# Optimization experiments

Measured on AMD Instinct MI355X. Metric: run time of the kernel, lower is better.

Reference implementation:

```python
import math
import jax
import jax.numpy as jnp
from jax import lax

D_MODEL = 1024
BATCH = 4
SEQ = 8192
DEPTH = 2

GRID_W = 64
CTX_LEN = 256

RW_HEADS = 6
RW_HEAD_DIM = 64
RW_WIDTH = 384
RW_DECAY_LORA = 64
RW_AAA_LORA = 64
RW_GATE_LORA = 128
RW_GN_EPS = 64e-5

S5_GROUPS = 16
S5_GROUP_CH = 16
S5_WIDTH = 256
S5_STATE = 64
S5_DT_MIN = 1e-3
S5_DT_MAX = 1e-1

ML_HEADS = 4
ML_HEAD_DIM = 96
ML_WIDTH = 384
ML_CHUNK = 64
ML_EPS = 1e-5

D_FF = 2816
N_BRANCH = 3
N_MOD = 9
LN_EPS = 1e-5
DEEPNORM_ALPHA = (2.0 * DEPTH) ** 0.25
DEEPNORM_BETA = (8.0 * DEPTH) ** -0.25

CONV_COLS = 3 * RW_WIDTH + 2 * ML_WIDTH
IN_SPLITS = (CONV_COLS, ML_WIDTH, ML_WIDTH, 4 * ML_HEADS, S5_WIDTH, RW_DECAY_LORA, RW_AAA_LORA, RW_GATE_LORA, N_BRANCH * D_MODEL)
IN_WIDTH = CONV_COLS + 2 * ML_WIDTH + 4 * ML_HEADS + S5_WIDTH + RW_DECAY_LORA + RW_AAA_LORA + RW_GATE_LORA + N_BRANCH * D_MODEL


def _split(z, sizes):
    parts, start = [], 0
    for s in sizes:
        parts.append(z[..., start:start + s])
        start += s
    return parts


def _standardize(x, eps):
    xf = x.astype(jnp.float32)
    xc = xf - jnp.mean(xf, axis=-1, keepdims=True)
    return xc * lax.rsqrt(jnp.mean(xc * xc, axis=-1, keepdims=True) + eps)


def _post_norm(x, delta, g, b):
    y = _standardize(DEEPNORM_ALPHA * x + delta, LN_EPS) * g.astype(jnp.float32) + b.astype(jnp.float32)
    return y.astype(x.dtype)


def _modulation(cvec, w, b):
    m = jnp.dot(jax.nn.silu(cvec), w) + b
    return jnp.split(m[..., None, :], N_MOD, axis=-1)


def _swiglu(u, wg, wu, wd):
    return jnp.dot(jax.nn.silu(jnp.dot(u, wg)) * jnp.dot(u, wu), wd)


def _ffn_half(x, shift, scale, gate, wg, wu, wd, g, b):
    u = x * (1.0 + scale) + shift
    return _post_norm(x, 0.5 * gate * _swiglu(u, wg, wu, wd), g, b)


def _conv_grid(z, w):
    b, l, ch = z.shape
    rows = l // GRID_W
    y = lax.conv_general_dilated(z.reshape(b, rows, GRID_W, ch), w[:, :, None, :].astype(z.dtype),
                                 window_strides=(1, 1), padding='SAME',
                                 dimension_numbers=('NHWC', 'HWIO', 'NHWC'), feature_group_count=ch)
    return y.reshape(b, l, ch)


def _conv_seq(z, w):
    wr = w[1].astype(z.dtype)
    zp = jnp.pad(z, ((0, 0), (1, 1), (0, 0)))
    return zp[:, :-2] * wr[0] + zp[:, 1:-1] * wr[1] + zp[:, 2:] * wr[2]


def _rwkv7_scan(r, w, k, v, kk, a, s0, reverse):
    def step(s, inp):
        r_t, w_t, k_t, v_t, kk_t, a_t = inp
        sa = jnp.einsum('bhvk,bhk->bhv', s, kk_t)
        s = s * w_t[:, :, None, :] - sa[..., None] * (kk_t * a_t)[:, :, None, :] + v_t[..., None] * k_t[:, :, None, :]
        return s, jnp.einsum('bhvk,bhk->bhv', s, r_t)
    xs = tuple(jnp.moveaxis(t, 1, 0) for t in (r, w, k, v, kk, a))
    s_fin, ys = lax.scan(step, s0, xs, reverse=reverse)
    return jnp.moveaxis(ys, 0, 1), s_fin


def _rwkv7_branch(r, k, v, w_dn, a_dn, g_dn, p, init):
    b, l, _ = r.shape
    f32 = jnp.float32
    hd = lambda t: t.astype(f32).reshape(b, l, RW_HEADS, RW_HEAD_DIM)
    rh, vh = hd(r), hd(v)
    kk = hd(k * p['rw_k_k'])
    kk = kk * lax.rsqrt(jnp.maximum(jnp.sum(kk * kk, axis=-1, keepdims=True), 1e-24))
    g = jnp.dot(jax.nn.sigmoid(g_dn), p['rw_g_up'])
    r_k = p['rw_r_k'].astype(f32)
    y_sum, bonus, finals = None, None, []
    for d, rev in enumerate((False, True)):
        w_log = -jax.nn.softplus(-(p['rw_w0'][d] + jnp.dot(jnp.tanh(w_dn), p['rw_w_up'][d]))) - 0.5
        decay = jnp.exp(-jnp.exp(w_log.astype(f32)))
        a = jax.nn.sigmoid(p['rw_a0'][d] + jnp.dot(a_dn, p['rw_a_up'][d]))
        k_d = hd(k * (1.0 + (a - 1.0) * p['rw_k_a']))
        s0 = jnp.zeros((b, RW_HEADS, RW_HEAD_DIM, RW_HEAD_DIM), f32) if init is None else init[d]
        y_d, s_d = _rwkv7_scan(rh, hd(decay), k_d, vh, kk, hd(a), s0, rev)
        bonus_d = jnp.sum(rh * k_d * r_k, axis=-1, keepdims=True) * vh
        y_sum = y_d if y_sum is None else y_sum + y_d
        bonus = bonus_d if bonus is None else bonus + bonus_d
        finals.append(s_d)
    y = _standardize(y_sum, RW_GN_EPS).reshape(b, l, RW_WIDTH) * p['rw_gn_g'].astype(f32) + p['rw_gn_b'].astype(f32)
    y = (y + bonus.reshape(b, l, RW_WIDTH)) * g
    return y.astype(r.dtype), finals


def _diag_combine(e1, e2):
    a1, b1 = e1
    a2, b2 = e2
    return a1 * a2, a2 * b1 + b2


def _s5_direction(ug, a_re, a_im, log_dt, b_re, b_im, c_re, c_im, x0, reverse):
    f32 = jnp.float32
    lam = lax.complex(jnp.minimum(a_re.astype(f32), -1e-4), a_im.astype(f32))
    a_bar = jnp.exp(lam * jnp.exp(log_dt.astype(f32))[:, None])
    b_bar = ((a_bar - 1.0) / lam)[..., None] * lax.complex(b_re.astype(f32), b_im.astype(f32))
    bu = jnp.einsum('blgh,gnh->blgn', ug.astype(jnp.complex64), b_bar)
    if reverse:
        bu = bu[:, ::-1]
    if x0 is not None:
        bu = bu.at[:, 0].add(a_bar * x0)
    a_seq = jnp.broadcast_to(a_bar, (1,) + bu.shape[1:])
    _, xs = lax.associative_scan(_diag_combine, (a_seq, bu), axis=1)
    y = jnp.einsum('blgn,ghn->blgh', xs, lax.complex(c_re.astype(f32), c_im.astype(f32))).real
    if reverse:
        y = y[:, ::-1]
    return y, xs[:, -1]


def _s5_branch(u, p, init):
    b, l, _ = u.shape
    f32 = jnp.float32
    ug = u.astype(f32).reshape(b, l, S5_GROUPS, S5_GROUP_CH)
    y = ug * p['s5_d'].astype(f32).reshape(S5_GROUPS, S5_GROUP_CH)
    finals = []
    for d, rev in enumerate((False, True)):
        y_d, x_d = _s5_direction(ug, p['s5_a_re'][d], p['s5_a_im'][d], p['s5_log_dt'][d],
                                 p['s5_b_re'][d], p['s5_b_im'][d], p['s5_c_re'][d], p['s5_c_im'][d],
                                 None if init is None else init[d], rev)
        y = y + y_d
        finals.append(x_d)
    y = jax.nn.gelu(y.reshape(b, l, S5_WIDTH))
    y = y * jax.nn.sigmoid(jnp.dot(y, p['s5_glu_w'].astype(f32)) + p['s5_glu_b'].astype(f32))
    return y.astype(u.dtype), finals


def _mlstm_direction(q, k, v, ig, fg, state0, reverse):
    if reverse:
        q, k, v, ig, fg = (t[:, ::-1] for t in (q, k, v, ig, fg))
    b, l, h, dh = q.shape
    nc = l // ML_CHUNK

    def chunks(t):
        t = t.reshape((b, nc, ML_CHUNK) + t.shape[2:])
        return jnp.moveaxis(jnp.moveaxis(t, 1, 0), 3, 2)

    lower_tri = jnp.tril(jnp.ones((ML_CHUNK, ML_CHUNK), dtype=bool))

    def step(carry, inp):
        c_prev, n_prev, m_prev = carry
        qc, kc, vc, ic, fc = inp
        bcum = jnp.cumsum(fc, axis=-1)
        logd = jnp.where(lower_tri, bcum[..., :, None] - bcum[..., None, :] + ic[..., None, :], -jnp.inf)
        log_inter = bcum + m_prev[..., None]
        m = jnp.maximum(log_inter, jnp.max(logd, axis=-1))
        inter = jnp.exp(log_inter - m)
        s = jnp.einsum('bhjd,bhsd->bhjs', qc, kc) * jnp.exp(logd - m[..., None])
        num = inter[..., None] * jnp.einsum('bhvk,bhjk->bhjv', c_prev, qc) + jnp.einsum('bhjs,bhsv->bhjv', s, vc)
        den = inter * jnp.einsum('bhk,bhjk->bhj', n_prev, qc) + jnp.sum(s, axis=-1)
        hc = num / jnp.maximum(jnp.abs(den), jnp.exp(-m))[..., None]
        b_last = bcum[..., -1]
        log_w = b_last[..., None] - bcum + ic
        m_new = jnp.maximum(b_last + m_prev, jnp.max(log_w, axis=-1))
        wgt = jnp.exp(log_w - m_new[..., None])
        dec = jnp.exp(b_last + m_prev - m_new)
        c_new = dec[..., None, None] * c_prev + jnp.einsum('bhs,bhsv,bhsk->bhvk', wgt, vc, kc)
        n_new = dec[..., None] * n_prev + jnp.einsum('bhs,bhsk->bhk', wgt, kc)
        return (c_new, n_new, m_new), hc

    state, hs = lax.scan(step, state0, tuple(chunks(t) for t in (q, k, v, ig, fg)))
    hs = jnp.moveaxis(jnp.moveaxis(hs, 2, 3), 0, 1).reshape(b, l, h, dh)
    if reverse:
        hs = hs[:, ::-1]
    return hs, state


def _mlstm_branch(q, k, v, o, gl, p, init):
    b, l, _ = q.shape
    f32 = jnp.float32
    hd = lambda t: t.astype(f32).reshape(b, l, ML_HEADS, ML_HEAD_DIM)
    qh = hd(jax.nn.silu(q))
    kh = hd(jax.nn.silu(k)) * (ML_HEAD_DIM ** -0.5)
    vh = hd(v)
    gates = gl.astype(f32).reshape(b, l, 2, 2, ML_HEADS) + p['ml_gate_b'].astype(f32)
    h_sum, finals = None, []
    for d, rev in enumerate((False, True)):
        if init is None:
            s0 = (jnp.zeros((b, ML_HEADS, ML_HEAD_DIM, ML_HEAD_DIM), f32),
                  jnp.zeros((b, ML_HEADS, ML_HEAD_DIM), f32),
                  jnp.zeros((b, ML_HEADS), f32))
        else:
            s0 = init[d]
        h_d, s_d = _mlstm_direction(qh, kh, vh, gates[:, :, d, 0], jax.nn.log_sigmoid(gates[:, :, d, 1]), s0, rev)
# ... rest of the reference not shown
```

## Files before the change

kernel.hip:

```cpp
#include <hip/hip_runtime.h>
#include <hip/hip_cooperative_groups.h>
#include <cstdio>
namespace cg = cooperative_groups;

typedef unsigned short bf16_t;
typedef _Float16 hf;
typedef hf hf4 __attribute__((ext_vector_type(4)));
typedef hf hf8 __attribute__((ext_vector_type(8)));
typedef __attribute__((ext_vector_type(8))) short bf16x8;
typedef __attribute__((ext_vector_type(4))) float f32x4;
typedef unsigned int u32x4 __attribute__((ext_vector_type(4)));

#define M_LAT 32768
#define M_ALL 33792
#define NTHR 256
#define LDS_BYTES 73728
#define ALPHA 1.41421356237f

#define W_GU0 0
#define W_D0 5767168
#define W_GU1 8650752
#define W_D1 14417920
#define W_IN 17301504
#define W_WUP0 23740416
// ... 13 lines not shown
  float* out; float* sctx; float* mod;
  bf16_t* U; bf16_t* Y; bf16_t* W; char* R; unsigned* bar;
};

__device__ __forceinline__ int get_tid() { int t = __builtin_amdgcn_workitem_id_x(); asm volatile("" : "+v"(t)); return t; }
__device__ __forceinline__ bf16_t f2bf(float f) { return __builtin_bit_cast(unsigned short, (_Float16)f); }
__device__ __forceinline__ float bf2f(bf16_t h) { return (float)__builtin_bit_cast(_Float16, h); }
__device__ __forceinline__ float sigmoidf_(float x) { return 1.f / (1.f + __expf(-x)); }
__device__ __forceinline__ float siluf_(float x) { return x / (1.f + __expf(-x)); }
__device__ __forceinline__ float* srow(const P& p, int m) { return m < M_LAT ? p.out + (size_t)m * 1024 : p.sctx + (size_t)(m - M_LAT) * 1024; }
__device__ __forceinline__ const float* modp(const P& p, int l, int m, int k) { int mv = m < M_LAT ? (m >> 13) : 4; return p.mod + (size_t)(l * 5 + mv) * 9216 + k * 1024; }
template <int C> __device__ __forceinline__ float dppf(float x) { return __int_as_float(__builtin_amdgcn_update_dpp(0, __float_as_int(x), C, 0xf, 0xf, false)); }
__device__ __forceinline__ float rowsum16(float x) { x += dppf<0x128>(x); x += dppf<0x124>(x); x += dppf<0x122>(x); x += dppf<0x121>(x); return x; }
__device__ __forceinline__ float wavesum(float x) { for (int o = 32; o > 0; o >>= 1) x += __shfl_xor(x, o); return x; }

template <int NB>
__device__ __forceinline__ void gemm_main_t(const bf16_t* __restrict__ A, int lda, const bf16_t* __restrict__ B, int ldb, int K,
                                          f32x4 (&acc)[4][NB], char* lds) {
  const int tid = get_tid(), lane = tid & 63, wid = tid >> 6, wr = wid >> 1, wc = wid & 1;
  const int fr = lane & 15, fq = lane >> 4;
  const int sr = tid >> 3, skc = tid & 7;
  const bf16_t* ga = A + (size_t)sr * lda + skc * 8;
  const bf16_t* gb = B + (size_t)sr * ldb + skc * 8;
  u32x4 ra0[4], rb0[NB], ra1[4], rb1[NB];
  const int soff = sr * 144 + skc * 16;
  const int nk = K >> 6;
  const int aoff = (wr * 64 + fr) * 144 + fq * 16;
  const int boff = 18432 + (wc * (NB * 16) + fr) * 144 + fq * 16;
#define G_LOAD(RA, RB, kt) { _Pragma("unroll") for (int i = 0; i < 4; ++i) { RA[i] = *(const u32x4*)(ga + (size_t)(i * 32) * lda + (kt) * 64); if (i < NB) RB[i] = *(const u32x4*)(gb + (size_t)(i * 32) * ldb + (kt) * 64); } }
#define G_STORE(RA, RB, buf) { char* d_ = lds + (buf) * 36864 + soff; _Pragma("unroll") for (int i = 0; i < 4; ++i) { *(u32x4*)(d_ + i * 32 * 144) = RA[i]; if (i < NB) *(u32x4*)(d_ + 18432 + i * 32 * 144) = RB[i]; } }
#define G_COMP(buf) { const char* cur = lds + (buf) * 36864; _Pragma("unroll") for (int ks = 0; ks < 2; ++ks) { hf8 af[4], bfr[NB]; \
    _Pragma("unroll") for (int m = 0; m < 4; ++m) af[m] = *(const hf8*)(cur + aoff + m * 16 * 144 + ks * 64); \
    _Pragma("unroll") for (int n = 0; n < NB; ++n) bfr[n] = *(const hf8*)(cur + boff + n * 16 * 144 + ks * 64); \
    _Pragma("unroll") for (int m = 0; m < 4; ++m) _Pragma("unroll") for (int n = 0; n < NB; ++n) acc[m][n] = __builtin_amdgcn_mfma_f32_16x16x32_f16(af[m], bfr[n], acc[m][n], 0, 0, 0); } }
  G_LOAD(ra0, rb0, 0)
  { const int k1 = nk > 1 ? 1 : 0; G_LOAD(ra1, rb1, k1) }
  G_STORE(ra0, rb0, 0)
  __syncthreads();
  for (int kt = 0; kt < nk; kt += 2) {
    { const int k2 = kt + 2 < nk ? kt + 2 : nk - 1; G_LOAD(ra0, rb0, k2) }
    G_COMP(0)
    G_STORE(ra1, rb1, 1)
    __syncthreads();
    { const int k3 = kt + 3 < nk ? kt + 3 : nk - 1; G_LOAD(ra1, rb1, k3) }
    if (kt + 1 < nk) G_COMP(1)
    G_STORE(ra0, rb0, 0)
    __syncthreads();
  }
}
__device__ __forceinline__ void gemm_main(const bf16_t* __restrict__ A, int lda, const bf16_t* __restrict__ B, int ldb, int K, f32x4 (&acc)[4][4], char* lds) {
  gemm_main_t<4>(A, lda, B, ldb, K, acc, lds);
}

__device__ __forceinline__ bool tile_map(int it, int Mt, int Nt, int SN, int& tm, int& tn) {
  const int b = blockIdx.x, xcd = b & 7, li = b >> 3, nloc = gridDim.x >> 3;
  const int T = 8 * SN; const int nsn = Nt / SN; const int nsuper = (Mt >> 3) * nsn;
  const int o = li + it * nloc; const int k = o / T, w = o - k * T;
  const int s = xcd + 8 * k;
  if (s >= nsuper) return false;
  const int sm = s / nsn, sn = s - sm * nsn;
  tm = sm * 8 + (w & 7); tn = sn * SN + (w >> 3);
  return true;
}
#define ZERO_ACC(a) _Pragma("unroll") for (int m_ = 0; m_ < 4; ++m_) _Pragma("unroll") for (int n_ = 0; n_ < 4; ++n_) a[m_][n_] = (f32x4){0.f, 0.f, 0.f, 0.f};
#define EPI_VARS const int tid = get_tid(), lane = tid & 63, wid = tid >> 6, wr = wid >> 1, wc = wid & 1, fr = lane & 15, fq = lane >> 4; (void)wr; (void)wc; (void)fr; (void)fq;
#define EPI_ROW_BEGIN(m0) _Pragma("unroll") for (int m = 0; m < 4; ++m) _Pragma("unroll") for (int j = 0; j < 4; ++j) { const int row = (m0) + wr * 64 + m * 16 + fq * 4 + j; (void)row;
#define EPI_COL_BEGIN(n0) _Pragma("unroll") for (int n = 0; n < 4; ++n) { const int col = (n0) + wc * 64 + n * 16 + fr; const float val = acc[m][n][j]; (void)col; (void)val;
#define EPI_COL_END }
#define EPI_ROW_END }
#define EPI_BEGIN(m0, n0) EPI_ROW_BEGIN(m0) EPI_COL_BEGIN(n0)
#define EPI_END } }

struct Job { const float* src; int K, N; int dst; int mode; };
__device__ __forceinline__ Job get_job(const P& p, int l, int j) {
  Job r; r.mode = 0;
  switch (j) {
    case 0: r.src = p.in[8] + (size_t)(l * 2 + 0) * 1024 * 2816; r.K = 1024; r.N = 2816; r.dst = W_GU0; r.mode = 1; break;
    case 1: r.src = p.in[9] + (size_t)(l * 2 + 0) * 1024 * 2816; r.K = 1024; r.N = 2816; r.dst = W_GU0; r.mode = 2; break;
    case 2: r.src = p.in[10] + (size_t)(l * 2 + 0) * 2816 * 1024; r.K = 2816; r.N = 1024; r.dst = W_D0; break;
    case 3: r.src = p.in[8] + (size_t)(l * 2 + 1) * 1024 * 2816; r.K = 1024; r.N = 2816; r.dst = W_GU1; r.mode = 1; break;
    case 4: r.src = p.in[9] + (size_t)(l * 2 + 1) * 1024 * 2816; r.K = 1024; r.N = 2816; r.dst = W_GU1; r.mode = 2; break;
    case 5: r.src = p.in[10] + (size_t)(l * 2 + 1) * 2816 * 1024; r.K = 2816; r.N = 1024; r.dst = W_D1; break;
    case 6: r.src = p.in[11] + (size_t)l * 1024 * 6288; r.K = 1024; r.N = 6288; r.dst = W_IN; break;
    case 7: r.src = p.in[14] + (size_t)(l * 2 + 0) * 64 * 384; r.K = 64; r.N = 384; r.dst = W_WUP0; break;
    case 8: r.src = p.in[14] + (size_t)(l * 2 + 1) * 64 * 384; r.K = 64; r.N = 384; r.dst = W_WUP1; break;
    case 9: r.src = p.in[16] + (size_t)(l * 2 + 0) * 64 * 384; r.K = 64; r.N = 384; r.dst = W_AUP0; break;
    case 10: r.src = p.in[16] + (size_t)(l * 2 + 1) * 64 * 384; r.K = 64; r.N = 384; r.dst = W_AUP1; break;
    case 11: r.src = p.in[17] + (size_t)l * 128 * 384; r.K = 128; r.N = 384; r.dst = W_GUP; break;
    case 12: r.src = p.in[31] + (size_t)l * 256 * 256; r.K = 256; r.N = 256; r.dst = W_GLU; break;
    case 13: r.src = p.in[35] + (size_t)l * 384 * 1024; r.K = 384; r.N = 1024; r.dst = W_UPRW; break;
    case 14: r.src = p.in[36] + (size_t)l * 256 * 1024; r.K = 256; r.N = 1024; r.dst = W_UPS5; break;
    case 15: r.src = p.in[37] + (size_t)l * 384 * 1024; r.K = 384; r.N = 1024; r.dst = W_UPML; break;
    default: r.src = p.in[39] + (size_t)l * 1024 * 1024; r.K = 1024; r.N = 1024; r.dst = W_OUT; break;
  }
  return r;
}
#define NJOBS 17
__device__ void mod_task(const P& p, int t, char* lds) {
  float* sc = (float*)lds;
  float* red = sc + 5 * 1024;
  const int tid = get_tid();
  for (int i = tid; i < 5 * 1024; i += NTHR) {
    int v = i >> 10, k = i & 1023;
    float c = v < 4 ? p.in[1][v * 1024 + k] : p.in[3][k];
    sc[i] = siluf_(c);
  }
  __syncthreads();
  const int c0 = t * 64; const int l = c0 / 9216; const int j0 = c0 % 9216;
  const int col = tid & 63, part = tid >> 6;
  const float* w = p.in[4] + ((size_t)l * 1024 + part * 256) * 9216 + j0 + col;
  float a0 = 0, a1 = 0, a2 = 0, a3 = 0, a4 = 0;
  const float* s = sc + part * 256;
#pragma unroll 8
  for (int i = 0; i < 256; ++i) {
    float wv = w[(size_t)i * 9216];
    a0 += s[i] * wv; a1 += s[1024 + i] * wv; a2 += s[2048 + i] * wv; a3 += s[3072 + i] * wv; a4 += s[4096 + i] * wv;
// ... 89 lines not shown
        *(uint2*)(p.U + (size_t)m * 1024 + lane * 4 + i * 256) = make_uint2(lo, hi);
      }
    }
  }
}

__device__ __forceinline__ void ph_ffn_up(const P& p, int s, int Mt, char* lds) {
  EPI_VARS
  bf16_t* HM = (bf16_t*)p.R;
  const bf16_t* Wt = p.W + (s ? W_GU1 : W_GU0);
  const int ntile = Mt * 44;
  for (int it = 0;; ++it) {
    int tm, tn; if (!tile_map(it, Mt, 44, 4, tm, tn)) break; const int m0 = tm * 128, n0 = tn * 128;
    f32x4 acc[4][4]; ZERO_ACC(acc)
    gemm_main(p.U + (size_t)m0 * 1024, 1024, Wt + (size_t)n0 * 1024, 1024, 1024, acc, lds);
    const int hb = ((n0 + wc * 64) >> 6) * 32;
#pragma unroll
    for (int m = 0; m < 4; ++m)
#pragma unroll
      for (int n = 0; n < 2; ++n)
#pragma unroll
        for (int j = 0; j < 4; ++j) {
          const int row = m0 + wr * 64 + m * 16 + fq * 4 + j; const int hc = hb + n * 16 + fr;
          HM[(size_t)row * 2816 + hc] = f2bf(siluf_(acc[m][n][j]) * acc[m][n + 2][j]);
        }
  }
}
__device__ __forceinline__ void ph_ffn_down(const P& p, int l, int s, int Mt, char* lds) {
  EPI_VARS
  const bf16_t* HM = (const bf16_t*)p.R;
  const bf16_t* Wt = p.W + (s ? W_D1 : W_D0);
  const int gk = s ? 8 : 2;
  const int ntile = Mt * 8;
  for (int it = 0;; ++it) {
    int tm, tn; if (!tile_map(it, Mt, 8, 8, tm, tn)) break; const int m0 = tm * 128, n0 = tn * 128;
    f32x4 acc[4][4]; ZERO_ACC(acc)
    gemm_main(HM + (size_t)m0 * 2816, 2816, Wt + (size_t)n0 * 2816, 2816, 2816, acc, lds);
    EPI_ROW_BEGIN(m0)
      float* sp = srow(p, row) + n0 + wc * 64 + fr; const float* gp = modp(p, l, row, gk) + n0 + wc * 64 + fr;
#pragma unroll
      for (int n = 0; n < 4; ++n) sp[n * 16] = ALPHA * sp[n * 16] + 0.5f * gp[n * 16] * acc[m][n][j];
    EPI_ROW_END
  }
}

#define RW_ZRW(p) ((hf*)(p).R)
#define RW_RKV(p) (RW_ZRW(p) + (size_t)M_ALL * 1152)
#define RW_LA(p) ((bf16_t*)(RW_RKV(p) + (size_t)M_ALL * 1152))
#define RW_KK(p) ((hf*)(RW_LA(p) + (size_t)M_ALL * 256))
#define RW_KD(p) (RW_KK(p) + (size_t)M_ALL * 384)
#define RW_KA(p) (RW_KD(p) + (size_t)2 * M_ALL * 384)
#define RW_YR(p) (RW_KA(p) + (size_t)2 * M_ALL * 384)

#define S5_Z(p) ((float*)(p).R)
#define S5_YG(p) ((bf16_t*)(S5_Z(p) + (size_t)M_ALL * 256))
#define S5_E(p) ((float2*)(S5_YG(p) + (size_t)M_ALL * 256))
#define S5_X(p) (S5_E(p) + (size_t)2 * 4 * 132 * 1024)

#define ML_Z(p) ((hf*)(p).R)
#define ML_GL(p) ((float*)(ML_Z(p) + (size_t)M_ALL * 1536))
#define ML_QK(p) ((hf*)(ML_GL(p) + (size_t)M_ALL * 16))
#define ML_DC(p) ((float*)(ML_QK(p) + (size_t)M_ALL * 768))
#define ML_DN(p) (ML_DC(p) + (size_t)4224 * 9216)
#define ML_SC(p) (ML_DN(p) + (size_t)4224 * 96)
#define ML_MP(p) (ML_SC(p) + (size_t)4224 * 2)

__device__ __forceinline__ void ph_z_rw(const P& p, char* lds) {
  EPI_VARS
  hf* ZRW = RW_ZRW(p); bf16_t* LA = RW_LA(p);
  const int Mt = 264; const int ntile = Mt * 11;
  for (int it = 0;; ++it) {
    int tm, tn; if (!tile_map(it, Mt, 11, 11, tm, tn)) break; const int m0 = tm * 128;
    const int wrow = tn < 9 ? tn * 128 : 2960 + (tn - 9) * 128;
    f32x4 acc[4][4]; ZERO_ACC(acc)
    gemm_main(p.U + (size_t)m0 * 1024, 1024, p.W + W_IN + (size_t)wrow * 1024, 1024, 1024, acc, lds);
    if (tn < 9) {
      EPI_BEGIN(m0, tn * 128)
        ZRW[(size_t)row * 1152 + col] = (hf)val;
      EPI_END
    } else {
      EPI_BEGIN(m0, (tn - 9) * 128)
        float o = col < 64 ? tanhf(val) : (col < 128 ? val : sigmoidf_(val));
        LA[(size_t)row * 256 + col] = f2bf(o);
      EPI_END
    }
  }
}
__device__ __forceinline__ void ph_z_s5(const P& p, char* lds) {
  EPI_VARS
  float* Z = S5_Z(p);
  const int Mt = 264; const int ntile = Mt * 2;
  for (int it = 0;; ++it) {
    int tm, tn; if (!tile_map(it, Mt, 2, 2, tm, tn)) break; const int m0 = tm * 128;
    f32x4 acc[4][4]; ZERO_ACC(acc)
    gemm_main(p.U + (size_t)m0 * 1024, 1024, p.W + W_IN + (size_t)(2704 + tn * 128) * 1024, 1024, 1024, acc, lds);
    EPI_BEGIN(m0, tn * 128)
      Z[(size_t)row * 256 + col] = val;
    EPI_END
  }
}
__device__ __forceinline__ void ph_z_ml(const P& p, char* lds) {
  EPI_VARS
  hf* Z = ML_Z(p); float* GL = ML_GL(p);
  const int Mt = 264; const int ntile = Mt * 13;
  for (int it = 0;; ++it) {
    int tm, tn; if (!tile_map(it, Mt, 13, 13, tm, tn)) break; const int m0 = tm * 128;
    f32x4 acc[4][4]; ZERO_ACC(acc)
    gemm_main(p.U + (size_t)m0 * 1024, 1024, p.W + W_IN + (size_t)(1152 + tn * 128) * 1024, 1024, 1024, acc, lds);
    if (tn < 12) {
      EPI_BEGIN(m0, tn * 128)
        Z[(size_t)row * 1536 + col] = (hf)val;
      EPI_END
    } else {
      EPI_BEGIN(m0, 0)
        if (col < 16) GL[(size_t)row * 16 + col] = val;
      EPI_END
    }
  }
}

__device__ __forceinline__ void ph_conv(const P& p, int l, int which) {
  const int nch = which == 0 ? 144 : 96;
  const int ldin = which == 0 ? 1152 : 1536;
  const hf* Zin = which == 0 ? RW_ZRW(p) : ML_Z(p);
  const int cbase = which == 0 ? 0 : 1152;
  const float* cw = p.in[12] + (size_t)l * 9 * 1920;
  const size_t total = (size_t)M_ALL * nch;
  for (size_t idx = (size_t)blockIdx.x * NTHR + get_tid(); idx < (total + 63) / 64 * 64; idx += (size_t)gridDim.x * NTHR) {
    const bool act = idx < total;
    const int m = act ? (int)(idx / nch) : 0; const int ch = act ? (int)(idx % nch) : 0; const int c0 = ch * 8;
    float o[8];
#pragma unroll
    for (int i = 0; i < 8; ++i) o[i] = 0.f;
    if (m < M_LAT) {
      const int bb = m >> 13, tt = m & 8191, gr = tt >> 6, gc = tt & 63;
#pragma unroll
      for (int dr = -1; dr <= 1; ++dr)
#pragma unroll
        for (int dc = -1; dc <= 1; ++dc) {
          const int rr = gr + dr, cc = gc + dc;
          if (rr >= 0 && rr < 128 && cc >= 0 && cc < 64) {
            const int mm = (bb << 13) + rr * 64 + cc;
            hf8 z = *(const hf8*)(Zin + (size_t)mm * ldin + c0);
            const float* w = cw + ((dr + 1) * 3 + (dc + 1)) * 1920 + cbase + c0;
            float4 w0 = *(const float4*)w, w1 = *(const float4*)(w + 4);
            o[0] += (float)z[0] * w0.x; o[1] += (float)z[1] * w0.y; o[2] += (float)z[2] * w0.z; o[3] += (float)z[3] * w0.w;
            o[4] += (float)z[4] * w1.x; o[5] += (float)z[5] * w1.y; o[6] += (float)z[6] * w1.z; o[7] += (float)z[7] * w1.w;
          }
        }
    } else {
// ... 162 lines not shown
            const f32x4 a0 = *(const f32x4*)(pr), a1 = *(const f32x4*)(pr + 16), a2 = *(const f32x4*)(pr + 32), a3 = *(const f32x4*)(pr + 48);
            const f32x4 sm = (a0 + a1) + (a2 + a3);
            const float y = (sm[0] + sm[1]) + (sm[2] + sm[3]);
            *(hf*)(ybuf + (c & 1) * 512 + (((s >> 3) * 8 + (lane >> 2)) * 16 + wid * 4 + (lane & 3)) * 2) = (hf)y;
          }
        }
      }
      if (c + 2 < NCH) RW_SSTORE(c + 2)
      __syncthreads();
    }
    if (tid < 32) {
      const int mb_ = RW_M0((NCH - 1) * RW_CH); const size_t mv = (size_t)(mb_ + sgn * (tid >> 1));
      *(uint4*)(g_y + mv * ldy) = *(const uint4*)(ybuf + ((NCH - 1) & 1) * 512 + tid * 16);
    }
    __syncthreads();
  }
}

__device__ __forceinline__ void ph_rwpost(const P& p, int l) {
  const hf* ZRW = RW_ZRW(p); const hf* RKV = RW_RKV(p); const hf* YR = RW_YR(p);
  const int lane = get_tid() & 63, wid = get_tid() >> 6;
  const int nw = gridDim.x * 4;
  for (int t = blockIdx.x * 4 + wid; t < M_ALL * 6; t += nw) {
    const int m = t / 6, h = t % 6; const int c = h * 64 + lane;
    const float ys = (float)RKV[(size_t)m * 1152 + 384 + c] + (float)YR[(size_t)m * 384 + c];
    const float mean = wavesum(ys) * (1.f / 64.f);
    const float xc = ys - mean;
    const float var = wavesum(xc * xc) * (1.f / 64.f);
    float y = xc * rsqrtf(var + 64e-5f) * p.in[21][(size_t)l * 384 + c] + p.in[22][(size_t)l * 384 + c];
    const float r = (float)RKV[(size_t)m * 1152 + c], v = (float)RKV[(size_t)m * 1152 + 768 + c];
    const float rk = p.in[20][(size_t)l * 384 + c];
    const float kd0 = (float)RW_KD(p)[(size_t)m * 384 + c], kd1 = (float)RW_KD(p)[((size_t)M_ALL + m) * 384 + c];
    const float bs = wavesum(r * (kd0 + kd1) * rk);
    y = (y + bs * v) * (float)ZRW[(size_t)m * 1152 + 768 + c];
    p.Y[(size_t)m * 1024 + c] = f2bf(y);
  }
}

struct S5C { float ar, ai; float br[16], bi[16]; };
__device__ __forceinline__ void s5_consts(const P& p, int l, int d, int g, int n, S5C& c) {
  const int ig = (l * 2 + d) * 16 + g;
  const float lr = fminf(p.in[23][(size_t)ig * 64 + n], -1e-4f), li = p.in[24][(size_t)ig * 64 + n];
  const float dt = expf(p.in[25][ig]);
  const float mag = expf(lr * dt);
  c.ar = mag * cosf(li * dt); c.ai = mag * sinf(li * dt);
  const float nr = c.ar - 1.f, ni = c.ai; const float den = 1.f / (lr * lr + li * li);
  const float cr = (nr * lr + ni * li) * den, ci = (ni * lr - nr * li) * den;
  const float* bre = p.in[26] + ((size_t)ig * 64 + n) * 16; const float* bim = p.in[27] + ((size_t)ig * 64 + n) * 16;
#pragma unroll
  for (int h = 0; h < 16; ++h) { const float xr = bre[h], xi = bim[h]; c.br[h] = cr * xr - ci * xi; c.bi[h] = cr * xi + ci * xr; }
}
__device__ __forceinline__ int s5_m0(int b, int tc) { return tc < 128 ? b * 8192 + tc * 64 : M_LAT + b * 256 + (tc - 128) * 64; }
__device__ __forceinline__ int chain_pos(int d, int tc) { return d == 0 ? (tc < 128 ? tc + 4 : tc - 128) : (tc < 128 ? 131 - tc : 131 - tc); }
__device__ __forceinline__ void ph_s5_pass(const P& p, int l, int pass, char* lds) {
  const int tid = get_tid(), lane = tid & 63, wid = tid >> 6, fr = lane & 15, fq = lane >> 4;
  float* ub = (float*)(lds + wid * 8448);
  char* xs = lds + wid * 8448 + 4096;
  const float* Z = S5_Z(p); float2* E = S5_E(p); const float2* X = S5_X(p); bf16_t* YG = S5_YG(p);
  const int nw = gridDim.x * 4;
  for (int t = blockIdx.x * 4 + wid; t < 4 * 132 * 16; t += nw) {
    const int g = t & 15, tc = (t >> 4) % 132, b = t / (16 * 132);
    const int m0 = s5_m0(b, tc);
#pragma unroll
    for (int i = 0; i < 4; ++i) { const int e = lane + i * 64; const int tok = e >> 2, q = e & 3;
      *(float4*)(ub + tok * 16 + q * 4) = *(const float4*)(Z + (size_t)(m0 + tok) * 256 + g * 16 + q * 4); }
    f32x4 yacc[4];
#pragma unroll
    for (int i = 0; i < 4; ++i) yacc[i] = (f32x4){0.f, 0.f, 0.f, 0.f};
    for (int d = 0; d < 2; ++d) {
      S5C c; s5_consts(p, l, d, g, lane, c);
      const int cp = chain_pos(d, tc);
      const size_t sidx = (((size_t)(d * 4 + b) * 132 + cp) * 16 + g) * 64 + lane;
      float xr = 0.f, xi = 0.f;
      hf8 cf[4];
      if (pass == 3) {
        float2 x0 = X[sidx]; xr = x0.x; xi = x0.y;
        const int ig = (l * 2 + d) * 16 + g;
#pragma unroll
        for (int ks = 0; ks < 4; ++ks) {
          const int c0 = ks * 32 + fq * 8;
          const float* src_ = (c0 < 64 ? p.in[28] : p.in[29]) + ((size_t)ig * 16 + fr) * 64 + (c0 & 63);
          const float sg = c0 < 64 ? 1.f : -1.f;
          const float4 v0 = *(const float4*)src_, v1 = *(const float4*)(src_ + 4);
          cf[ks][0] = (hf)(sg * v0.x); cf[ks][1] = (hf)(sg * v0.y); cf[ks][2] = (hf)(sg * v0.z); cf[ks][3] = (hf)(sg * v0.w);
          cf[ks][4] = (hf)(sg * v1.x); cf[ks][5] = (hf)(sg * v1.y); cf[ks][6] = (hf)(sg * v1.z); cf[ks][7] = (hf)(sg * v1.w);
        }
      }
#pragma unroll 1
      for (int jb = 0; jb < 4; ++jb) {
        const int tb = d ? 3 - jb : jb;
#pragma unroll 4
        for (int jj = 0; jj < 16; ++jj) {
          const int t16 = d ? 15 - jj : jj;
          const float* u = ub + (tb * 16 + t16) * 16;
          float br = 0.f, bi = 0.f;
#pragma unroll
          for (int h = 0; h < 16; ++h) { const float uv = u[h]; br += c.br[h] * uv; bi += c.bi[h] * uv; }
          const float nr = c.ar * xr - c.ai * xi + br, ni = c.ar * xi + c.ai * xr + bi;
          xr = nr; xi = ni;
          if (pass == 3) { *(hf*)(xs + t16 * 272 + lane * 2) = (hf)xr; *(hf*)(xs + t16 * 272 + 128 + lane * 2) = (hf)xi; }
        }
        if (pass == 3) {
          f32x4 acc = (f32x4){0.f, 0.f, 0.f, 0.f};
#pragma unroll
          for (int ks = 0; ks < 4; ++ks) {
            const hf8 af = *(const hf8*)(xs + fr * 272 + ks * 64 + fq * 16);
            acc = __builtin_amdgcn_mfma_f32_16x16x32_f16(af, cf[ks], acc, 0, 0, 0);
          }
#pragma unroll
          for (int i = 0; i < 4; ++i) if (i == tb) yacc[i] += acc;
        }
      }
      if (pass == 1) E[sidx] = make_float2(xr, xi);
    }
    if (pass == 3) {
      const float dsk = p.in[30][(size_t)l * 256 + g * 16 + fr];
#pragma unroll
      for (int i = 0; i < 4; ++i)
#pragma unroll
        for (int j = 0; j < 4; ++j) {
          const int tok = i * 16 + fq * 4 + j;
          float y = yacc[i][j] + dsk * ub[tok * 16 + fr];
          const float inner = 0.7978845608028654f * (y + 0.044715f * y * y * y);
          y = 0.5f * y * (1.f + tanhf(inner));
          YG[(size_t)(m0 + tok) * 256 + g * 16 + fr] = f2bf(y);
        }
    }
  }
}
__device__ __forceinline__ void ph_s5_carry(const P& p, int l) {
  const float2* E = S5_E(p); float2* X = S5_X(p);
  for (int t = blockIdx.x * NTHR + get_tid(); t < 8192; t += gridDim.x * NTHR) {
    const int n = t & 63, g = (t >> 6) & 15, b = (t >> 10) & 3, d = t >> 12;
    const int ig = (l * 2 + d) * 16 + g;
    const float lr = fminf(p.in[23][(size_t)ig * 64 + n], -1e-4f), li = p.in[24][(size_t)ig * 64 + n];
    const float dt = expf(p.in[25][ig]);
    const float mag = expf(lr * dt * 64.f);
    float ar = expf(lr * dt) * cosf(li * dt), ai = expf(lr * dt) * sinf(li * dt);
#pragma unroll
    for (int i = 0; i < 6; ++i) { const float r2 = ar * ar - ai * ai, i2 = 2.f * ar * ai; ar = r2; ai = i2; }
    (void)mag;
    float xr = 0.f, xi = 0.f;
    const size_t base = (((size_t)(d * 4 + b) * 132) * 16 + g) * 64 + n;
    for (int cp0 = 0; cp0 < 132; cp0 += 12) {
      float2 ev[12];
#pragma unroll
      for (int u = 0; u < 12; ++u) ev[u] = E[base + (size_t)(cp0 + u) * 1024];
#pragma unroll
      for (int u = 0; u < 12; ++u) {
        X[base + (size_t)(cp0 + u) * 1024] = make_float2(xr, xi);
        const float nr = ar * xr - ai * xi + ev[u].x, ni = ar * xi + ai * xr + ev[u].y;
        xr = nr; xi = ni;
      }
    }
  }
}
__device__ __forceinline__ void ph_glu(const P& p, int l, char* lds) {
  EPI_VARS
  const bf16_t* YG = S5_YG(p);
  const int Mt = 264; const int ntile = Mt * 2;
  const float* gb = p.in[32] + (size_t)l * 256;
  for (int it = 0;; ++it) {
    int tm, tn; if (!tile_map(it, Mt, 2, 2, tm, tn)) break; const int m0 = tm * 128, n0 = tn * 128;
    f32x4 acc[4][4]; ZERO_ACC(acc)
    gemm_main(YG + (size_t)m0 * 256, 256, p.W + W_GLU + (size_t)n0 * 256, 256, 256, acc, lds);
    EPI_BEGIN(m0, n0)
      const float y = bf2f(YG[(size_t)row * 256 + col]);
      p.Y[(size_t)row * 1024 + 384 + col] = f2bf(y * sigmoidf_(val + gb[col]));
    EPI_END
  }
}

__device__ __forceinline__ float logsigf_(float x) { return fminf(x, 0.f) - log1pf(__expf(-fabsf(x))); }
__device__ __forceinline__ void ml_gates(const P& p, int l, int d, int h, int m0, int lane, float& bcum, float& ic) {
  const int tok = d ? 63 - lane : lane;
  const float* gl = ML_GL(p) + (size_t)(m0 + tok) * 16;
  const float* gb = p.in[33] + (size_t)(l * 2 + d) * 8;
  ic = gl[d * 8 + h] + gb[h];
  float f = logsigf_(gl[d * 8 + 4 + h] + gb[4 + h]);
#pragma unroll
  for (int o = 1; o < 64; o <<= 1) { float v = __shfl_up(f, o); if (lane >= o) f += v; }
  bcum = f;
}
__device__ __forceinline__ void ml_gates2(const P& p, int l, int d, int h, int m0, int lane, float& bc, float& ic, float& tot) {
  const float* gl = ML_GL(p) + (size_t)(m0 + lane) * 16;
  const float* gb = p.in[33] + (size_t)(l * 2 + d) * 8;
  ic = gl[d * 8 + h] + gb[h];
  const float f0 = logsigf_(gl[d * 8 + 4 + h] + gb[4 + h]);
  float f = f0;
#pragma unroll
  for (int o = 1; o < 64; o <<= 1) { float v = __shfl_up(f, o); if (lane >= o) f += v; }
  tot = __shfl(f, 63);
  bc = d ? (tot - f + f0) : f;
}
#define MLQ 208
#define MLS 144
__device__ __forceinline__ void ph_ml_a(const P& p, int l, char* lds) {
  char* vt = lds; char* kt = lds + 13824; float* wg = (float*)(lds + 27648);
  const int tid = get_tid(), lane = tid & 63, wid = tid >> 6, fr = lane & 15, fq = lane >> 4;
  const hf* QK = ML_QK(p); const hf* Z = ML_Z(p);
  for (int t = blockIdx.x; t < 4224; t += gridDim.x) {
    const int tc = t % 132, h = (t / 132) & 3, b = (t / 528) & 3, d = t / 2112;
    const int m0 = s5_m0(b, tc); const int cp = chain_pos(d, tc);
    const size_t task = ((size_t)((d * 4 + b) * 4 + h)) * 132 + cp;
    if (wid == 0) {
      float bc, ic, tot; ml_gates2(p, l, d, h, m0, lane, bc, ic, tot);
      const float lw = tot - bc + ic;
      float mx = lw;
      for (int o = 32; o > 0; o >>= 1) mx = fmaxf(mx, __shfl_xor(mx, o));
      wg[lane] = __expf(lw - mx);
      if (lane == 0) { ML_SC(p)[task * 2] = mx; ML_SC(p)[task * 2 + 1] = tot; }
    }
    __syncthreads();
    for (int e = tid; e < 64 * 12; e += NTHR) {
      const int tok = e & 63, q = e >> 6;
      const hf8 kv = *(const hf8*)(QK + (size_t)(m0 + tok) * 768 + 384 + h * 96 + q * 8);
      const hf8 vv = *(const hf8*)(Z + (size_t)(m0 + tok) * 1536 + 768 + h * 96 + q * 8);
      const float w = wg[tok];
#pragma unroll
      for (int i = 0; i < 8; ++i) {
        *(hf*)(kt + (q * 8 + i) * MLS + tok * 2) = kv[i];
        *(hf*)(vt + (q * 8 + i) * MLS + tok * 2) = (hf)((float)vv[i] * w);
      }
// ... 278 lines not shown
}
__device__ __forceinline__ void xcd_barrier_complete(unsigned* bar, unsigned x, unsigned& nloc, unsigned& nx) {
    const unsigned G = gridDim.x * gridDim.y * gridDim.z;
    unsigned sum, cnt, mine, sp = 0u;
    for (;;) {
        sum = 0u; cnt = 0u; mine = 0u;
#pragma unroll
        for (unsigned j = 0; j < 16; ++j) { const unsigned c = xb_ld(&bar[XB_XCNT(j)]); sum += c; cnt += (c > 0u) ? 1u : 0u; mine = (j == x) ? c : mine; }
        if (sum == G) break;
        __builtin_amdgcn_s_sleep(1);
        if ((++sp & 255u) == 0u) { if (xb_ld(&bar[XB_TMO])) break; if (sp > XB_SPIN_CAP) { atomicAdd(&bar[XB_TMO], 1u); break; } }
    }
    nloc = mine > 0u ? mine : 1u; nx = cnt > 0u ? cnt : 1u;
}

__device__ __forceinline__ void xcd_barrier(const XcdBarrier& b) {
    asm volatile("s_waitcnt vmcnt(0)" ::: "memory");
    __syncthreads();
    if (__builtin_amdgcn_workitem_id_x() == 0) {
        unsigned* bar = b.bar;
        __builtin_amdgcn_s_waitcnt(0);
        unsigned nloc = b.st[0], nx = b.st[1];
        if (nloc == 0u) { xcd_barrier_complete(bar, b.x, nloc, nx); b.st[0] = nloc; b.st[1] = nx; }
        const unsigned old = xb_add(&bar[XB_XSUB(b.x)], 1u);
        const unsigned gen = old / nloc;
        if (old + 1u == (gen + 1u) * nloc) {
            __builtin_amdgcn_fence(__ATOMIC_RELEASE, "agent");
            asm volatile("s_waitcnt vmcnt(0)" ::: "memory");
            const unsigned og = xb_add(&bar[XB_TOP], 1u);
            const unsigned tg = og / nx;
            if (og + 1u == (tg + 1u) * nx) xb_add(&bar[XB_TOPGEN], 1u);
            else XB_SPIN(xb_ld(&bar[XB_TOPGEN]) == tg, bar);
            __builtin_amdgcn_fence(__ATOMIC_ACQUIRE, "agent");
            xb_add(&bar[XB_XGEN(b.x)], 1u);
            asm volatile("s_waitcnt vmcnt(0)" ::: "memory");
        } else {
            XB_SPIN(xb_ld(&bar[XB_XGEN(b.x)]) == gen, bar);
            __builtin_amdgcn_fence(__ATOMIC_ACQUIRE, "agent");
            asm volatile("s_waitcnt vmcnt(0)" ::: "memory");
        }
    }
    __syncthreads();
}


#define SYNC xcd_barrier(xb); asm volatile("" : "+s"(l));
__global__ void __launch_bounds__(NTHR, 2) mega(P pv) {
#define p pv
  __shared__ __attribute__((aligned(16))) char lds[LDS_BYTES];
  __shared__ uint4 xb_words;
  cg::grid_group grid = cg::this_grid();
  {
    const int t0 = __builtin_amdgcn_workitem_id_x();
    if (blockIdx.x == 0) for (int i = t0; i < XCD_BAR_WORDS; i += NTHR) pv.bar[i] = 0u;
    if (t0 == 0) xb_words = make_uint4(0u, 0u, 0u, 0u);
    __threadfence();
    grid.sync();
  }
  XcdBarrier xb = xcd_barrier_post(pv.bar, (volatile LAS unsigned*)&xb_words);
  for (int l = 0; l < 2; ++l) {
    const bool last = (l == 1);
    const int Mt2 = last ? 256 : 264;
    const int Mr2 = last ? M_LAT : M_ALL;
    ph_convert(p, l, l == 0, lds); SYNC
    if (l == 0) { ph_rows(p, 0, 0, 0, M_ALL, true, 0, 0); SYNC }
    ph_ffn_up(p, 0, 264, lds); SYNC
    ph_ffn_down(p, l, 0, 264, lds); SYNC
    ph_rows(p, 1, l, 0, M_ALL, true, l, 3); SYNC
    ph_z_rw(p, lds); SYNC
    ph_conv(p, l, 0); SYNC
    ph_lora(p, l, lds); SYNC
    ph_rwscan(p, lds); SYNC
    ph_rwpost(p, l); SYNC
    ph_z_s5(p, lds); SYNC
    ph_s5_pass(p, l, 1, lds); SYNC
    ph_s5_carry(p, l); SYNC
    ph_s5_pass(p, l, 3, lds); SYNC
    ph_glu(p, l, lds); SYNC
    ph_z_ml(p, lds); SYNC
    ph_conv(p, l, 1); SYNC
    ph_ml_a(p, l, lds); SYNC
    ph_ml_b(p); SYNC
    ph_ml_c(p, l, lds); SYNC
    ph_gates(p, l, Mt2, lds); SYNC
    ph_merge(p, l, Mt2, lds); SYNC
    ph_wout(p, l, Mt2, lds); SYNC
    ph_rows(p, 1, l, 1, Mr2, true, l, 6); SYNC
    ph_ffn_up(p, 1, Mt2, lds); SYNC
    ph_ffn_down(p, l, 1, Mt2, lds); SYNC
    ph_rows(p, 1, l, 2, Mr2, !last, l + 1, 0);
    if (!last) { SYNC }
  }
#undef p
}

extern "C" void kernel_launch(void* const* d_in, const int* in_sizes, int n_in, void* d_out, int out_size, void* d_ws, size_t ws_size,
                              hipStream_t stream) {
  static int grid_blocks = 0;
  if (!grid_blocks) {
    int dev = 0, cus = 0, per_cu = 0;
    hipGetDevice(&dev);
    hipDeviceGetAttribute(&cus, hipDeviceAttributeMultiprocessorCount, dev);
    hipOccupancyMaxActiveBlocksPerMultiprocessor(&per_cu, mega, NTHR, 0);
    if (per_cu > 2) per_cu = 2;
    grid_blocks = cus * per_cu;
  }
  P p{};
  for (int i = 0; i < 40; ++i) p.in[i] = (const float*)d_in[i];
  char* ws = (char*)d_ws;
  size_t off = 0;
  p.W = (bf16_t*)(ws + off); off += (size_t)W_TOTAL * 2;
  p.mod = (float*)(ws + off); off += (size_t)2 * 5 * 9216 * 4;
  p.sctx = (float*)(ws + off); off += (size_t)1024 * 1024 * 4;
  p.bar = (unsigned*)(ws + off); off += (size_t)16384;
  p.U = (bf16_t*)(ws + off); off += (size_t)M_ALL * 1024 * 2;
  p.Y = (bf16_t*)(ws + off); off += (size_t)M_ALL * 1024 * 2;
  p.R = ws + off;
  p.out = (float*)d_out;
  if (off + (size_t)M_ALL * 9728 > ws_size) fprintf(stderr, "workspace too small: need %zu have %zu\n", off + (size_t)M_ALL * 9728, ws_size);
  void* args[] = {&p};
  hipError_t e = hipLaunchCooperativeKernel((void*)mega, dim3(grid_blocks), dim3(NTHR), args, 0, stream);
  if (e != hipSuccess) fprintf(stderr, "cooperative launch failed: %s (grid %d)\n", hipGetErrorString(e), grid_blocks);
}
```

Baseline: 11.40 ms.

## Run S5 branch concurrently with RWKV scan on disjoint block subsets

Splits the persistent grid so the first 192 blocks run the RWKV scan while the remaining blocks run the whole S5 stage (input projection, two scan passes, carry, GLU), synchronised by a new counter-based sub-barrier instead of full grid barriers. S5 buffers are remapped into reuse regions (Z stored as fp16 in the RWKV LA area, YG in the FFN weight slot) so both branches can coexist in memory. The goal is to fill idle CUs during the latency-bound RWKV scan and remove four grid-wide syncs. It risks load imbalance between the subsets, aliasing hazards from the reused buffers, and some precision loss from the fp16 Z.

```diff
diff --git a/kernel.hip b/kernel.hip
--- a/kernel.hip
+++ b/kernel.hip
@@ -89,8 +89,8 @@
   gemm_main_t<4>(A, lda, B, ldb, K, acc, lds);
 }
 
-__device__ __forceinline__ bool tile_map(int it, int Mt, int Nt, int SN, int& tm, int& tn) {
-  const int b = blockIdx.x, xcd = b & 7, li = b >> 3, nloc = gridDim.x >> 3;
+__device__ __forceinline__ bool tile_map_v(int b, int nb, int it, int Mt, int Nt, int SN, int& tm, int& tn) {
+  const int xcd = b & 7, li = b >> 3, nloc = nb >> 3;
   const int T = 8 * SN; const int nsn = Nt / SN; const int nsuper = (Mt >> 3) * nsn;
   const int o = li + it * nloc; const int k = o / T, w = o - k * T;
   const int s = xcd + 8 * k;
@@ -99,6 +99,7 @@
   tm = sm * 8 + (w & 7); tn = sn * SN + (w >> 3);
   return true;
 }
+__device__ __forceinline__ bool tile_map(int it, int Mt, int Nt, int SN, int& tm, int& tn) { return tile_map_v(blockIdx.x, gridDim.x, it, Mt, Nt, SN, tm, tn); }
 #define ZERO_ACC(a) _Pragma("unroll") for (int m_ = 0; m_ < 4; ++m_) _Pragma("unroll") for (int n_ = 0; n_ < 4; ++n_) a[m_][n_] = (f32x4){0.f, 0.f, 0.f, 0.f};
 #define EPI_VARS const int tid = get_tid(), lane = tid & 63, wid = tid >> 6, wr = wid >> 1, wc = wid & 1, fr = lane & 15, fq = lane >> 4; (void)wr; (void)wc; (void)fr; (void)fq;
 #define EPI_ROW_BEGIN(m0) _Pragma("unroll") for (int m = 0; m < 4; ++m) _Pragma("unroll") for (int j = 0; j < 4; ++j) { const int row = (m0) + wr * 64 + m * 16 + fq * 4 + j; (void)row;
@@ -294,10 +295,10 @@
 #define RW_KA(p) (RW_KD(p) + (size_t)2 * M_ALL * 384)
 #define RW_YR(p) (RW_KA(p) + (size_t)2 * M_ALL * 384)
 
-#define S5_Z(p) ((float*)(p).R)
-#define S5_YG(p) ((bf16_t*)(S5_Z(p) + (size_t)M_ALL * 256))
-#define S5_E(p) ((float2*)(S5_YG(p) + (size_t)M_ALL * 256))
-#define S5_X(p) (S5_E(p) + (size_t)2 * 4 * 132 * 1024)
+#define S5_ZH(p) ((hf*)RW_LA(p))
+#define S5_YG(p) ((p).W + W_GU0)
+#define S5_E(p) ((float2*)((p).R + (size_t)M_ALL * 9728))
+#define S5_X(p) S5_E(p)
 
 #define ML_Z(p) ((hf*)(p).R)
 #define ML_GL(p) ((float*)(ML_Z(p) + (size_t)M_ALL * 1536))
@@ -328,16 +329,16 @@
     }
   }
 }
-__device__ __forceinline__ void ph_z_s5(const P& p, char* lds) {
+__device__ __forceinline__ void ph_z_s5(const P& p, char* lds, int vb, int nvb) {
   EPI_VARS
-  float* Z = S5_Z(p);
-  const int Mt = 264; const int ntile = Mt * 2;
+  hf* Z = S5_ZH(p);
+  const int Mt = 264;
   for (int it = 0;; ++it) {
-    int tm, tn; if (!tile_map(it, Mt, 2, 2, tm, tn)) break; const int m0 = tm * 128;
+    int tm, tn; if (!tile_map_v(vb, nvb, it, Mt, 2, 2, tm, tn)) break; const int m0 = tm * 128;
     f32x4 acc[4][4]; ZERO_ACC(acc)
     gemm_main(p.U + (size_t)m0 * 1024, 1024, p.W + W_IN + (size_t)(2704 + tn * 128) * 1024, 1024, 1024, acc, lds);
     EPI_BEGIN(m0, tn * 128)
-      Z[(size_t)row * 256 + col] = val;
+      Z[(size_t)row * 256 + col] = (hf)val;
     EPI_END
   }
 }
@@ -606,18 +607,19 @@
 }
 __device__ __forceinline__ int s5_m0(int b, int tc) { return tc < 128 ? b * 8192 + tc * 64 : M_LAT + b * 256 + (tc - 128) * 64; }
 __device__ __forceinline__ int chain_pos(int d, int tc) { return d == 0 ? (tc < 128 ? tc + 4 : tc - 128) : (tc < 128 ? 131 - tc : 131 - tc); }
-__device__ __forceinline__ void ph_s5_pass(const P& p, int l, int pass, char* lds) {
+__device__ __forceinline__ void ph_s5_pass(const P& p, int l, int pass, char* lds, int vb, int nvb) {
   const int tid = get_tid(), lane = tid & 63, wid = tid >> 6, fr = lane & 15, fq = lane >> 4;
   float* ub = (float*)(lds + wid * 8448);
   char* xs = lds + wid * 8448 + 4096;
-  const float* Z = S5_Z(p); float2* E = S5_E(p); const float2* X = S5_X(p); bf16_t* YG = S5_YG(p);
-  const int nw = gridDim.x * 4;
-  for (int t = blockIdx.x * 4 + wid; t < 4 * 132 * 16; t += nw) {
+  const hf* Z = S5_ZH(p); float2* E = S5_E(p); const float2* X = S5_X(p); bf16_t* YG = S5_YG(p);
+  const int nw = nvb * 4;
+  for (int t = vb * 4 + wid; t < 4 * 132 * 16; t += nw) {
     const int g = t & 15, tc = (t >> 4) % 132, b = t / (16 * 132);
     const int m0 = s5_m0(b, tc);
 #pragma unroll
     for (int i = 0; i < 4; ++i) { const int e = lane + i * 64; const int tok = e >> 2, q = e & 3;
-      *(float4*)(ub + tok * 16 + q * 4) = *(const float4*)(Z + (size_t)(m0 + tok) * 256 + g * 16 + q * 4); }
+      const hf4 zv = *(const hf4*)(Z + (size_t)(m0 + tok) * 256 + g * 16 + q * 4);
+      *(float4*)(ub + tok * 16 + q * 4) = make_float4((float)zv[0], (float)zv[1], (float)zv[2], (float)zv[3]); }
     f32x4 yacc[4];
 #pragma unroll
     for (int i = 0; i < 4; ++i) yacc[i] = (f32x4){0.f, 0.f, 0.f, 0.f};
@@ -682,9 +684,9 @@
     }
   }
 }
-__device__ __forceinline__ void ph_s5_carry(const P& p, int l) {
-  const float2* E = S5_E(p); float2* X = S5_X(p);
-  for (int t = blockIdx.x * NTHR + get_tid(); t < 8192; t += gridDim.x * NTHR) {
+__device__ __forceinline__ void ph_s5_carry(const P& p, int l, int vb, int nvb) {
+  float2* E = S5_E(p); float2* X = S5_X(p);
+  for (int t = vb * NTHR + get_tid(); t < 8192; t += nvb * NTHR) {
     const int n = t & 63, g = (t >> 6) & 15, b = (t >> 10) & 3, d = t >> 12;
     const int ig = (l * 2 + d) * 16 + g;
     const float lr = fminf(p.in[23][(size_t)ig * 64 + n], -1e-4f), li = p.in[24][(size_t)ig * 64 + n];
@@ -709,13 +711,13 @@
     }
   }
 }
-__device__ __forceinline__ void ph_glu(const P& p, int l, char* lds) {
+__device__ __forceinline__ void ph_glu(const P& p, int l, char* lds, int vb, int nvb) {
   EPI_VARS
   const bf16_t* YG = S5_YG(p);
-  const int Mt = 264; const int ntile = Mt * 2;
+  const int Mt = 264;
   const float* gb = p.in[32] + (size_t)l * 256;
   for (int it = 0;; ++it) {
-    int tm, tn; if (!tile_map(it, Mt, 2, 2, tm, tn)) break; const int m0 = tm * 128, n0 = tn * 128;
+    int tm, tn; if (!tile_map_v(vb, nvb, it, Mt, 2, 2, tm, tn)) break; const int m0 = tm * 128, n0 = tn * 128;
     f32x4 acc[4][4]; ZERO_ACC(acc)
     gemm_main(YG + (size_t)m0 * 256, 256, p.W + W_GLU + (size_t)n0 * 256, 256, 256, acc, lds);
     EPI_BEGIN(m0, n0)
@@ -723,6 +725,30 @@
       p.Y[(size_t)row * 1024 + 384 + col] = f2bf(y * sigmoidf_(val + gb[col]));
     EPI_END
   }
+}
+
+__device__ __forceinline__ void sub_barrier(unsigned* cnt, unsigned target) {
+  asm volatile("s_waitcnt vmcnt(0)" ::: "memory");
+  __syncthreads();
+  if (__builtin_amdgcn_workitem_id_x() == 0) {
+    __builtin_amdgcn_fence(__ATOMIC_RELEASE, "agent");
+    asm volatile("s_waitcnt vmcnt(0)" ::: "memory");
+    __hip_atomic_fetch_add(cnt, 1u, __ATOMIC_RELAXED, __HIP_MEMORY_SCOPE_AGENT);
+    unsigned sp = 0;
+    while (__hip_atomic_load(cnt, __ATOMIC_RELAXED, __HIP_MEMORY_SCOPE_AGENT) < target) { __builtin_amdgcn_s_sleep(2); if (++sp > (1u << 22)) break; }
+    __builtin_amdgcn_fence(__ATOMIC_ACQUIRE, "agent");
+    asm volatile("s_waitcnt vmcnt(0)" ::: "memory");
+  }
+  __syncthreads();
+}
+__device__ __forceinline__ void ph_s5_stage(const P& p, int l, char* lds, int vb, int nvb) {
+  unsigned* cnt = p.bar + 3584;
+  const unsigned base = (unsigned)(l * 4) * (unsigned)nvb;
+  ph_z_s5(p, lds, vb, nvb);            sub_barrier(cnt, base + 1u * nvb);
+  ph_s5_pass(p, l, 1, lds, vb, nvb);   sub_barrier(cnt, base + 2u * nvb);
+  ph_s5_carry(p, l, vb, nvb);          sub_barrier(cnt, base + 3u * nvb);
+  ph_s5_pass(p, l, 3, lds, vb, nvb);   sub_barrier(cnt, base + 4u * nvb);
+  ph_glu(p, l, lds, vb, nvb);
 }
 
 __device__ __forceinline__ float logsigf_(float x) { return fminf(x, 0.f) - log1pf(__expf(-fabsf(x))); }
@@ -1107,7 +1133,7 @@
   cg::grid_group grid = cg::this_grid();
   {
     const int t0 = __builtin_amdgcn_workitem_id_x();
-    if (blockIdx.x == 0) for (int i = t0; i < XCD_BAR_WORDS; i += NTHR) pv.bar[i] = 0u;
+    if (blockIdx.x == 0) for (int i = t0; i < 4096; i += NTHR) pv.bar[i] = 0u;
     if (t0 == 0) xb_words = make_uint4(0u, 0u, 0u, 0u);
     __threadfence();
     grid.sync();
@@ -1125,13 +1151,14 @@
     ph_z_rw(p, lds); SYNC
     ph_conv(p, l, 0); SYNC
     ph_lora(p, l, lds); SYNC
-    ph_rwscan(p, lds); SYNC
+    {
+      const int ns = gridDim.x >= 384 ? 192 : 0;
+      if (ns == 0 || blockIdx.x < 192) ph_rwscan(p, lds);
+      if (ns == 0) { SYNC }
+      if ((int)blockIdx.x >= ns) ph_s5_stage(p, l, lds, (int)blockIdx.x - ns, (int)gridDim.x - ns);
+      SYNC
+    }
     ph_rwpost(p, l); SYNC
-    ph_z_s5(p, lds); SYNC
-    ph_s5_pass(p, l, 1, lds); SYNC
-    ph_s5_carry(p, l); SYNC
-    ph_s5_pass(p, l, 3, lds); SYNC
-    ph_glu(p, l, lds); SYNC
     ph_z_ml(p, lds); SYNC
     ph_conv(p, l, 1); SYNC
     ph_ml_a(p, l, lds); SYNC
```

New measurement: 10.85 ms. -4.8%, faster.
